# Performance work log

Measured on AMD Instinct MI355X. Metric: run time of the kernel, lower is better.

The kernel has to match this reference:

```python
import jax
import jax.numpy as jnp
from jax import lax

D_MODEL = 2048
BATCH = 16
SEQ = 256
DEPTH = 2
DEC_BATCH = 8
DEC_SEQ = 4096
PAST_LEN = 512

GRID_W = 64
HEAD_DIM = 128
A_HEADS = 8
A_KV_HEADS = 2
A_GROUP = A_HEADS // A_KV_HEADS
A_WIDTH = A_HEADS * HEAD_DIM
A_KV_WIDTH = A_KV_HEADS * HEAD_DIM
WINDOW = 128
ATT_BLOCK = 128
ROPE_THETA = 10000.0
MASK_VALUE = -1e30
B_HEADS = 4
B_DK = 128
B_DV = 128
B_KEY_WIDTH = B_HEADS * B_DK
B_WIDTH = B_HEADS * B_DV
B_CHUNK = 32
C_GROUPS = 4
C_CHUNK = 128
C_WIDTH = D_MODEL // 4
C_GROUP_DIM = C_WIDTH // C_GROUPS
MIX_WIDTH = A_WIDTH + B_WIDTH + C_WIDTH
IN_SIZES = (A_WIDTH, A_KV_WIDTH, A_KV_WIDTH, A_WIDTH,
            B_KEY_WIDTH, B_KEY_WIDTH, B_KEY_WIDTH, B_WIDTH, B_WIDTH,
            C_WIDTH, C_WIDTH, C_WIDTH)
IN_COLS = 2 * A_WIDTH + 2 * A_KV_WIDTH + 3 * B_KEY_WIDTH + 2 * B_WIDTH + 3 * C_WIDTH
EPS = 1e-6


def rms_norm(x, g):
    xf = x.astype(jnp.float32)
    y = xf * lax.rsqrt(jnp.mean(xf * xf, axis=-1, keepdims=True) + EPS)
    return (y * g.astype(jnp.float32)).astype(x.dtype)


def layer_norm(x, g, b):
    xf = x.astype(jnp.float32)
    xc = xf - jnp.mean(xf, axis=-1, keepdims=True)
    y = xc * lax.rsqrt(jnp.mean(xc * xc, axis=-1, keepdims=True) + EPS)
    return (y * g.astype(jnp.float32) + b.astype(jnp.float32)).astype(x.dtype)


def adaln(cvec, w, b):
    m = jax.nn.silu(cvec) @ w + b
    return jnp.split(m, 3, axis=-1)


def split_proj(p):
    parts, start = [], 0
    for size in IN_SIZES:
        parts.append(p[..., start:start + size])
        start += size
    return parts


def axial_rope_tables(T):
    n_rows = T // GRID_W
    row = jnp.repeat(jnp.arange(n_rows), GRID_W).astype(jnp.float32)
    col = jnp.tile(jnp.arange(GRID_W), n_rows).astype(jnp.float32)
    half = HEAD_DIM // 2
    freq = ROPE_THETA ** (-jnp.arange(0, half, 2, dtype=jnp.float32) / half)
    ang = jnp.concatenate([row[:, None] * freq, col[:, None] * freq], axis=-1)
    return jnp.cos(ang), jnp.sin(ang)


def apply_axial_rope(x, cos, sin):
    T = x.shape[1]
    q4 = HEAD_DIM // 4
    xf = x.astype(jnp.float32).reshape(x.shape[:-1] + (2, 2, q4))
    x1 = xf[..., 0, :]
    x2 = xf[..., 1, :]
    cs = cos.reshape(T, 2, q4)[None, :, None]
    sn = sin.reshape(T, 2, q4)[None, :, None]
    out = jnp.stack([x1 * cs - x2 * sn, x2 * cs + x1 * sn], axis=-2)
    return out.reshape(x.shape).astype(x.dtype)


def sink_attend(qb, keys, vals, mask, sink):
    f32 = jnp.float32
    s = jnp.einsum('bhgqd,bhkd->bhgqk', qb.astype(f32), keys.astype(f32)) * (HEAD_DIM ** -0.5)
    if mask is not None:
        s = jnp.where(mask, s, MASK_VALUE)
    sk = sink.astype(f32).reshape(A_KV_HEADS, A_GROUP)[None, :, :, None, None]
    m = jnp.maximum(jnp.max(s, axis=-1, keepdims=True), sk)
    p = jnp.exp(s - m)
    denom = jnp.sum(p, axis=-1, keepdims=True) + jnp.exp(sk - m)
    out = jnp.einsum('bhgqk,bhkd->bhgqd', p / denom, vals.astype(f32))
    return out.astype(qb.dtype)


def query_blocks(q):
    Bn, T = q.shape[:2]
    return q.reshape(Bn, T // ATT_BLOCK, ATT_BLOCK, A_KV_HEADS, A_GROUP, HEAD_DIM).transpose(1, 0, 3, 4, 2, 5)


def merge_blocks(o, Bn, T):
    return o.transpose(1, 0, 4, 2, 3, 5).reshape(Bn, T, A_WIDTH)


def ctx_attention(q, k, v, sink):
    Bn, L = q.shape[:2]
    out = lax.map(lambda qi: sink_attend(qi, k, v, None, sink), query_blocks(q))
    return merge_blocks(out, Bn, L)


def latent_attention(q, k, v, k_ctx, v_ctx, sink):
    Bn, T = q.shape[:2]
    nblk = T // ATT_BLOCK
    Lc = k_ctx.shape[2]
    pad = ((0, 0), (0, 0), (ATT_BLOCK, ATT_BLOCK), (0, 0))
    kp = jnp.pad(k, pad)
    vp = jnp.pad(v, pad)
    q_off = jnp.arange(ATT_BLOCK)
    k_off = jnp.arange(3 * ATT_BLOCK) - ATT_BLOCK
    band = jnp.abs(k_off[None, :] - q_off[:, None]) <= WINDOW
    ctx_mask = jnp.ones((ATT_BLOCK, Lc), dtype=bool)
    k_ctx = k_ctx.astype(k.dtype)
    v_ctx = v_ctx.astype(v.dtype)

    def block(args):
        j, qi = args
        kb = lax.dynamic_slice_in_dim(kp, j * ATT_BLOCK, 3 * ATT_BLOCK, axis=2)
        vb = lax.dynamic_slice_in_dim(vp, j * ATT_BLOCK, 3 * ATT_BLOCK, axis=2)
        kpos = j * ATT_BLOCK + k_off
        valid = band & ((kpos >= 0) & (kpos < T))[None, :]
        keys = jnp.concatenate([kb, k_ctx], axis=2)
        vals = jnp.concatenate([vb, v_ctx], axis=2)
        mask = jnp.concatenate([valid, ctx_mask], axis=1)
        return sink_attend(qi, keys, vals, mask, sink)

    out = lax.map(block, (jnp.arange(nblk), query_blocks(q)))
    return merge_blocks(out, Bn, T)


def qkv_heads(aq, ak, av, qg, kg, rope):
    Bn, T = aq.shape[:2]
    q = rms_norm(aq.reshape(Bn, T, A_HEADS, HEAD_DIM), qg)
    k = rms_norm(ak.reshape(Bn, T, A_KV_HEADS, HEAD_DIM), kg)
    if rope is not None:
        q = apply_axial_rope(q, *rope)
        k = apply_axial_rope(k, *rope)
    v = av.reshape(Bn, T, A_KV_HEADS, HEAD_DIM)
    return q, k.transpose(0, 2, 1, 3), v.transpose(0, 2, 1, 3)


def hgrn_scan(q, k, v, logf, s0):
    Bn, T = q.shape[:2]
    nC = T // B_CHUNK

    def to_chunks(a):
        return a.reshape(Bn, nC, B_CHUNK, B_HEADS, a.shape[-1]).transpose(1, 0, 3, 2, 4)

    causal = jnp.tril(jnp.ones((B_CHUNK, B_CHUNK), dtype=bool))

    def step(S, xs):
        qc, kc, vc, lfc = xs
        b = jnp.cumsum(lfc, axis=-2)
        qe = qc * jnp.exp(b)
        ke = kc * jnp.exp(-b)
        att = jnp.where(causal, jnp.einsum('bhtd,bhsd->bhts', qe, ke), 0.0)
        o = jnp.einsum('bhtd,bhdv->bhtv', qe, S) + jnp.einsum('bhts,bhsv->bhtv', att, vc)
        b_last = b[..., -1:, :]
        S = jnp.exp(b_last)[..., 0, :, None] * S + jnp.einsum('bhsd,bhsv->bhdv', kc * jnp.exp(b_last - b), vc)
        return S, o

    s_end, o = lax.scan(step, s0, (to_chunks(q), to_chunks(k), to_chunks(v), to_chunks(logf)))
    o = o.transpose(1, 0, 3, 2, 4).reshape(Bn, T, B_HEADS, B_DV)
    return o, s_end


def hgrn_mixer(bq, bff, bfb, bi, bg, lb, norm_g, s0_f, s0_b):
    f32 = jnp.float32
    Bn, T = bq.shape[:2]

    def heads(a, d):
        return a.astype(f32).reshape(Bn, T, B_HEADS, d)

    q = jax.nn.silu(heads(bq, B_DK))
    v = heads(bi, B_DV)
    lbh = lb.astype(f32).reshape(2, B_HEADS, B_DK)

    def gates(z, lbd):
        logf = jax.nn.log_sigmoid(z) + jnp.log1p(lbd * jnp.exp(-z))
        return logf, (1.0 - lbd) * jax.nn.sigmoid(-z)

    lf_f, k_f = gates(heads(bff, B_DK), lbh[0])
    lf_b, k_b = gates(heads(bfb, B_DK), lbh[1])
    o_f, s_f = hgrn_scan(q, k_f, v, lf_f, s0_f.astype(f32))

    def rev(a):
        return jnp.flip(a, axis=1)

    o_b, s_b = hgrn_scan(rev(q), rev(k_b), rev(v), rev(lf_b), s0_b.astype(f32))
    o = rms_norm(o_f + rev(o_b), norm_g).reshape(Bn, T, B_WIDTH)
    return o.astype(bg.dtype) * jax.nn.silu(bg), s_f, s_b


def sgu_mixer(cu, cv, cg, ln_g, ln_b, w_s, b_s):
    Bn, T = cu.shape[:2]
    vn = layer_norm(cv, ln_g, ln_b).reshape(Bn, T // C_CHUNK, C_CHUNK, C_GROUPS, C_GROUP_DIM)
    s = jnp.einsum('gpq,bnqgc->bnpgc', w_s, vn) + jnp.transpose(b_s)[None, None, :, :, None]
    return cu * s.reshape(Bn, T, C_WIDTH) * jax.nn.silu(cg)


def layer_step(x, cvec, p, rope, attend, s0_f, s0_b):
    norm_g, w_ada, b_ada, w_in, qg, kg, lb, hg, lng, lnb, ws, bs, w_out = p
    shift, scale, gate = adaln(cvec, w_ada, b_ada)
    h = rms_norm(x, norm_g) * (1.0 + scale) + shift
    aq, ak, av, ag, bq, bff, bfb, bi, bg, cu, cv, cg = split_proj(h @ w_in)
    q, k, v = qkv_heads(aq, ak, av, qg, kg, rope)
    a_out = attend(q, k, v) * jax.nn.silu(ag)
    b_out, s_f, s_b = hgrn_mixer(bq, bff, bfb, bi, bg, lb, hg, s0_f, s0_b)
    c_out = sgu_mixer(cu, cv, cg, lng, lnb, ws, bs)
    y = jnp.concatenate([a_out, b_out, c_out], axis=-1) @ w_out
    return x + gate * y, k, v, s_f, s_b


def setup_inputs(seed: int = 0) -> dict:
    key = jax.random.key(seed)
    ks = jax.random.split(key, 21)

    def n(k, s):
        return jax.random.normal(k, s, jnp.float32)

    return {
        'x_prompt': n(ks[0], (BATCH, SEQ, D_MODEL)),
        'x_sample': n(ks[1], (DEC_BATCH, DEC_SEQ, D_MODEL)),
        'cache_k': n(ks[2], (DEC_BATCH, DEPTH, A_KV_HEADS, PAST_LEN, HEAD_DIM)),
        'cache_v': n(ks[3], (DEC_BATCH, DEPTH, A_KV_HEADS, PAST_LEN, HEAD_DIM)),
        'state_hgrn': 0.3 * n(ks[4], (DEC_BATCH, DEPTH, 2, B_HEADS, B_DK, B_DV)),
        'c': n(ks[5], (DEC_BATCH, D_MODEL)),
        'c_ctx': n(ks[6], (D_MODEL,)),
        'norm_g': 1.0 + 0.05 * n(ks[7], (DEPTH, D_MODEL)),
        'w_ada': (0.2 * D_MODEL ** -0.5) * n(ks[8], (DEPTH, D_MODEL, 3 * D_MODEL)),
        'b_ada': 0.02 * n(ks[9], (DEPTH, 3 * D_MODEL)),
        'w_in': (D_MODEL ** -0.5) * n(ks[10], (DEPTH, D_MODEL, IN_COLS)),
        'q_norm_g': 1.0 + 0.05 * n(ks[11], (DEPTH, HEAD_DIM)),
        'k_norm_g': 1.0 + 0.05 * n(ks[12], (DEPTH, HEAD_DIM)),
        'attn_sink': 0.5 * n(ks[13], (DEPTH, A_HEADS)),
        'hgrn_lb': n(ks[14], (DEPTH, 2, B_KEY_WIDTH)),
# ... rest of the reference not shown
```

## Files before the change

kernel.hip:

```cpp
#include <hip/hip_runtime.h>
#include <hip/hip_cooperative_groups.h>
#include <cstdio>
#include <cstdint>
namespace cg = cooperative_groups;
namespace pg8 {
#define PG8_LAS __attribute__((address_space(3)))
typedef unsigned short bf16_t;
typedef short bf16x8 __attribute__((ext_vector_type(8)));
typedef float f32x4 __attribute__((ext_vector_type(4)));
typedef unsigned u32x4 __attribute__((ext_vector_type(4)));
constexpr int BM = 256, BK = 64, HALF = 128, HTB = HALF * BK * 2  , STAGE_BYTES = 8 * HTB, NXCD = 8, WGM = 4;

__host__ __device__ __forceinline__ int lds_byte(int r, int c) { const int st = (r >> 4) * 2 + (c >> 5), rr = r & 15, cc = c & 31, ob = rr * 64 + cc * 2; return st * 1024 + (ob ^ (((ob >> 9) & 1) << 5)); }
__host__ __device__ __forceinline__ void stage_rc(int b, int& R, int& C) { const int st = b / 1024, sb = b % 1024, swz = sb ^ (((sb >> 9) & 1) << 5); R = (st >> 1) * 16 + swz / 64; C = (st & 1) * 32 + (swz % 64) / 2; }
__host__ __device__ __forceinline__ int perm32(int rho) { const int n = rho >> 4, i = rho & 15; return 8 * (i >> 2) + 4 * n + (i & 3); }

struct Unit { int pm, pn; };
struct Gemm { const bf16_t* A; const bf16_t* Bt; int M, N, K; };

struct StaticOrder {
    int nM, nN, nwg, G, c;
    __host__ __device__ void init(int M, int N, int G_, int c_) { nM = M / BM; nN = N / BM; nwg = nM * nN; G = G_; c = c_; }
    __host__ __device__ bool next(int i, Unit& u) const {
        const long L = (long)i * G + c; if (L >= nwg) return false;
// ... 126 lines not shown
            PG8_LDB(B1, 1, 1); PG8_STAGE(PG8_SB(1, 0), b3, voffB);
            PG8_BAR; PG8_WAIT_L(0); PG8_MMA(0, 1, At, B1); PG8_BAR;
            PG8_LDA(At, 1, 1); PG8_STAGE(PG8_SA(1, 0), a3, voffA);
            PG8_BAR; PG8_WAIT_L(0); PG8_MMA(1, 0, At, B0); PG8_BAR; PG8_SCHED;
            PG8_STAGE(PG8_SB(1, 1), b3 + hstep, voffB);
            PG8_WAIT_V(6); PG8_BAR; PG8_MMA(1, 1, At, B1); PG8_BAR;
            }
        }
        if constexpr (ALIGN_EPI) { if (wr == 0) PG8_BAR; }
        if constexpr (!Epi::AFTER_DRAIN) { E(acc, cur, wr, wc, fr, fq); S.done(cur); }
        if (!has_next) break;
#pragma unroll
        for (int a = 0; a < 2; ++a)
#pragma unroll
            for (int b = 0; b < 2; ++b)
#pragma unroll
                for (int m = 0; m < 4; ++m)
#pragma unroll
                    for (int n = 0; n < 2; ++n) acc[a][b][m][n] = (f32x4){0.f, 0.f, 0.f, 0.f};
        cur = nxt; cA = nA; cB = nB; ++ui;
        if constexpr (ALIGN_EPI) { if (wr == 1) PG8_BAR; }
    }
    PG8_WAIT_V(0);
    if constexpr (!ALIGN_EPI) { if (wr == 0) PG8_BAR; }
    PG8_BAR;
    if constexpr (Epi::AFTER_DRAIN) { E.fused(acc, cur, wr, wc, fr, fq, lds, wid, lane); S.done(cur); }
#undef PG8_SA
#undef PG8_SB
#undef PG8_STAGE
#undef PG8_LDA
#undef PG8_LDB
#undef PG8_MMA
#undef PG8_WAIT_V
#undef PG8_WAIT_L
#undef PG8_BAR
#undef PG8_SCHED
}
}

typedef unsigned short bf16;
typedef float f32x4 __attribute__((ext_vector_type(4)));
typedef short bf16x8 __attribute__((ext_vector_type(8)));
typedef short bf16x4 __attribute__((ext_vector_type(4)));
typedef unsigned u32x4 __attribute__((ext_vector_type(4)));
typedef unsigned u32x2 __attribute__((ext_vector_type(2)));
typedef float f32x2_t __attribute__((ext_vector_type(2)));
typedef __bf16 bf16x2_t __attribute__((ext_vector_type(2)));

constexpr int DM = 2048, NCTX_ROWS = 4096, M_ROWS = 36864, NP = 6656, NMOD = 6144;
constexpr int C_AQ = 0, C_AK = 1024, C_AV = 1280, C_AG = 1536, C_BQ = 2560, C_BFF = 3072, C_BFB = 3584, C_BI = 4096, C_BG = 4608, C_CU = 5120, C_CV = 5632, C_CG = 6144;
constexpr size_t MiB = 1u << 20;
constexpr size_t WS_CTL = 0, WS_ROPE = 4096, WS_MOD = 32768, WS_WIN = 1 * MiB, WS_WOUT = 53 * MiB, WS_H = 70 * MiB, WS_P = 214 * MiB, WS_O = 682 * MiB, WS_SLOC = 826 * MiB, WS_DLOG = 858 * MiB, WS_KC = 859 * MiB, WS_VCT = 863 * MiB, WS_END = 867 * MiB;
constexpr size_t OUT_Y = 0, OUT_K = 75497472, OUT_V = 77594624, OUT_S = 79691776;
constexpr int LDS_BYTES = 147456, LDS_BCAST = 147456 - 64;
constexpr float EPSN = 1e-6f, LOG2E = 1.4426950408889634f;
constexpr int N_HL = 256, N_AL = 1024, N_AC = 128, N_HC = 64, N_SG = 288;

struct Prm {
    const float *x_prompt, *x_sample, *cache_k, *cache_v, *state, *c, *c_ctx, *norm_g, *w_ada, *b_ada, *w_in, *qg, *kg, *sink, *hlb, *hg, *lng, *lnb, *sgw, *sgb, *w_out;
    float* out; unsigned char* ws;
};

__device__ __forceinline__ float bf2f(unsigned u) { return __builtin_bit_cast(float, u << 16); }
__device__ __forceinline__ unsigned cvtpk(float lo, float hi) { f32x2_t v = {lo, hi}; bf16x2_t b = __builtin_convertvector(v, bf16x2_t); return __builtin_bit_cast(unsigned, b); }
__device__ __forceinline__ unsigned short f2bf1(float f) { return (unsigned short)(cvtpk(f, 0.f) & 0xffffu); }
__device__ __forceinline__ void unpack8(u32x4 v, float* o) {
    o[0] = bf2f(v.x & 0xffffu); o[1] = __builtin_bit_cast(float, v.x & 0xffff0000u); o[2] = bf2f(v.y & 0xffffu); o[3] = __builtin_bit_cast(float, v.y & 0xffff0000u);
    o[4] = bf2f(v.z & 0xffffu); o[5] = __builtin_bit_cast(float, v.z & 0xffff0000u); o[6] = bf2f(v.w & 0xffffu); o[7] = __builtin_bit_cast(float, v.w & 0xffff0000u);
}
__device__ __forceinline__ u32x4 pack8(const float* x) { u32x4 r; r.x = cvtpk(x[0], x[1]); r.y = cvtpk(x[2], x[3]); r.z = cvtpk(x[4], x[5]); r.w = cvtpk(x[6], x[7]); return r; }
__device__ __forceinline__ bf16x8 pack8f(f32x4 a, f32x4 b) { u32x4 r; r.x = cvtpk(a[0], a[1]); r.y = cvtpk(a[2], a[3]); r.z = cvtpk(b[0], b[1]); r.w = cvtpk(b[2], b[3]); return __builtin_bit_cast(bf16x8, r); }
__device__ __forceinline__ bf16x8 ld_perm(const bf16* p) {
    u32x2 a = *(const u32x2*)p, b = *(const u32x2*)(p + 16); u32x4 r; r.x = a.x; r.y = a.y; r.z = b.x; r.w = b.y; return __builtin_bit_cast(bf16x8, r);
}
__device__ __forceinline__ int perm32(int k) { return ((k & 12) << 1) + (k & 3) + ((k & 16) >> 2); }
__device__ __forceinline__ float silu_f(float x) { return x * __builtin_amdgcn_rcpf(1.f + __expf(-x)); }
template <int M> __device__ __forceinline__ float shx(float v, int lane) {
    if constexpr (M < 32) return __builtin_bit_cast(float, __builtin_amdgcn_ds_swizzle(__builtin_bit_cast(int, v), (M << 10) | 0x1f));
    else return __builtin_bit_cast(float, __builtin_amdgcn_ds_bpermute((lane ^ 32) << 2, __builtin_bit_cast(int, v)));
}
__device__ __forceinline__ f32x4 mfma16(bf16x8 a, bf16x8 b, f32x4 c) { return __builtin_amdgcn_mfma_f32_16x16x32_bf16(a, b, c, 0, 0, 0); }
__device__ __forceinline__ const float* xrow_ptr(const float* xp, const float* xs, int m) { return m < NCTX_ROWS ? xp + (size_t)m * DM : xs + (size_t)(m - NCTX_ROWS) * DM; }
__device__ __forceinline__ int mod_index(int m) { return m < NCTX_ROWS ? 0 : 1 + ((m - NCTX_ROWS) >> 12); }

__device__ __forceinline__ void transpose_item(const float* W, int K, int N, bf16* WT, float* scr, int item, int lane) {
    const int nblk = N / 32, kb = item / nblk, nb = item % nblk, k0 = 64 * kb, n0 = 32 * nb;
    float tv[32];
#pragma unroll
    for (int i = 0; i < 32; ++i) tv[i] = W[(size_t)(k0 + 2 * i + (lane >> 5)) * N + n0 + (lane & 31)];
#pragma unroll
    for (int i = 0; i < 32; ++i) scr[(2 * i + (lane >> 5)) * 33 + (lane & 31)] = tv[i];
    __builtin_amdgcn_s_waitcnt(0); __builtin_amdgcn_wave_barrier();
    const int c = lane & 7;
#pragma unroll
    for (int j = 0; j < 4; ++j) { const int n = (lane >> 3) + 8 * j; const float* s = scr + (8 * c) * 33 + n;
        u32x4 o; o.x = cvtpk(s[0 * 33], s[1 * 33]); o.y = cvtpk(s[2 * 33], s[3 * 33]); o.z = cvtpk(s[4 * 33], s[5 * 33]); o.w = cvtpk(s[6 * 33], s[7 * 33]);
        *(u32x4*)(WT + (size_t)(n0 + n) * K + k0 + 8 * c) = o; }
    __builtin_amdgcn_s_waitcnt(0); __builtin_amdgcn_wave_barrier();
}

__device__ __forceinline__ void phase0(const Prm& p, unsigned char* lds) {
    int tid_ = threadIdx.x; asm volatile("" : "+v"(tid_)); const int tid = tid_, lane = tid & 63, w = tid >> 6, G = gridDim.x;
    float* mod = (float*)(p.ws + WS_MOD);
    for (int g = blockIdx.x; g < 192; g += G) {
        float* sc = (float*)lds; float* red = (float*)(lds + 73728);
        __syncthreads();
        for (int e = tid; e < 9 * 2048; e += 512) { const int j = e >> 11, k = e & 2047; const float v = j == 0 ? p.c_ctx[k] : p.c[(j - 1) * 2048 + k]; sc[e] = silu_f(v); }
// ... 123 lines not shown
    const size_t cbase = ((((size_t)b * 2 + l) * 2 + kvh) * 8) * 8192;
    u32x4 rA0, rA1, rA2, rA3;
#define AT_KP0(j) (lat ? q0 - 128 + 64 * (i_lo + (j)) : 64 * (j))
#define AT_LOAD(j, r0, r1, r2, r3) do { if ((j) < nloc) { const int kp0_ = AT_KP0(j); \
            const bf16* ks_ = P + (size_t)(rowbase + kp0_ + ki8) * NP + C_AK + kvh * 128 + d1; r0 = *(const u32x4*)ks_; r1 = *(const u32x4*)(ks_ + 32); \
            const bf16* vs_ = P + (size_t)(rowbase + kp0_ + (tid & 63)) * NP + C_AV + kvh * 128 + (tid >> 6) * 16; r2 = *(const u32x4*)vs_; r3 = *(const u32x4*)(vs_ + 8); } \
        else { const size_t o_ = cbase + (size_t)((j) - nloc) * 8192 + tid * 8; r0 = *(const u32x4*)(Kc + o_); r1 = *(const u32x4*)(Kc + o_ + 4096); r2 = *(const u32x4*)(Vct + o_); r3 = *(const u32x4*)(Vct + o_ + 4096); } } while (0)
#define AT_WRITE(j, Ks, Vt, r0, r1, r2, r3) do { if ((j) < nloc) { const int kp0_ = AT_KP0(j); const int t_ = kp0_ + ki8, pos_ = ax ? (t_ & 63) : (t_ >> 6); \
            float cs_[8], sn_[8], x1_[8], x2_[8]; \
            _Pragma("unroll") for (int i = 0; i < 8; ++i) { const float a_ = (float)pos_ * AT_FREQ(i); cs_[i] = __cosf(a_); sn_[i] = __sinf(a_); } \
            unpack8(r0, x1_); unpack8(r1, x2_); qk_norm_rope(x1_, x2_, kg, d1, lat, cs_, sn_, 1.f); \
            *(u32x4*)((Ks) + ki8 * 136 + d1) = pack8(x1_); *(u32x4*)((Ks) + ki8 * 136 + d1 + 32) = pack8(x2_); \
            if (!lat && (j) == qb) { int tz_ = t_ * 128 + d1; asm volatile("" : "+v"(tz_)); float* ko = p.out + OUT_K + ((((size_t)b * 2 + l) * 2 + kvh) * 256) * 128 + tz_; \
                *(f32x4*)ko = (f32x4){x1_[0], x1_[1], x1_[2], x1_[3]}; *(f32x4*)(ko + 4) = (f32x4){x1_[4], x1_[5], x1_[6], x1_[7]}; \
                *(f32x4*)(ko + 32) = (f32x4){x2_[0], x2_[1], x2_[2], x2_[3]}; *(f32x4*)(ko + 36) = (f32x4){x2_[4], x2_[5], x2_[6], x2_[7]}; } \
            const int kiv_ = tid & 63, dg_ = tid >> 6; float v_[16]; unpack8(r2, v_); unpack8(r3, v_ + 8); \
            const int kpos_ = (kiv_ & 32) + perm32(kiv_ & 31); \
            _Pragma("unroll") for (int i = 0; i < 16; ++i) (Vt)[(dg_ * 16 + i) * 72 + kpos_] = f2bf1(v_[i]); \
            if (!lat && (j) == qb) { int kz_ = (kp0_ + kiv_) * 128 + dg_ * 16; asm volatile("" : "+v"(kz_)); float* vo = p.out + OUT_V + ((((size_t)b * 2 + l) * 2 + kvh) * 256) * 128 + kz_; \
                _Pragma("unroll") for (int i = 0; i < 4; ++i) *(f32x4*)(vo + 4 * i) = (f32x4){v_[4 * i], v_[4 * i + 1], v_[4 * i + 2], v_[4 * i + 3]}; } } \
        else { *(u32x4*)((Ks) + (tid >> 4) * 136 + (tid & 15) * 8) = r0; *(u32x4*)((Ks) + (32 + (tid >> 4)) * 136 + (tid & 15) * 8) = r1; \
            *(u32x4*)((Vt) + (tid >> 3) * 72 + (tid & 7) * 8) = r2; *(u32x4*)((Vt) + (64 + (tid >> 3)) * 72 + (tid & 7) * 8) = r3; } } while (0)
    __syncthreads();
    AT_LOAD(0, rA0, rA1, rA2, rA3);
    {
        const int t = q0 + ki8, pos = ax ? (t & 63) : (t >> 6);
        float cs[8], sn[8];
#pragma unroll
        for (int i = 0; i < 8; ++i) { const float a = (float)pos * AT_FREQ(i); cs[i] = __cosf(a); sn[i] = __sinf(a); }
#pragma unroll
        for (int g = 0; g < 4; ++g) {
            const bf16* src = P + (size_t)(rowbase + t) * NP + C_AQ + (kvh * 4 + g) * 128 + d1;
            float x1[8], x2[8]; unpack8(__builtin_nontemporal_load((const u32x4*)src), x1); unpack8(__builtin_nontemporal_load((const u32x4*)(src + 32)), x2);
            qk_norm_rope(x1, x2, qg, d1, lat, cs, sn, 0.08838834764831845f * LOG2E);
            *(u32x4*)(Qs + (g * 64 + ki8) * 136 + d1) = pack8(x1); *(u32x4*)(Qs + (g * 64 + ki8) * 136 + d1 + 32) = pack8(x2);
        }
    }
    AT_WRITE(0, (bf16*)lds, (bf16*)lds + 8704, rA0, rA1, rA2, rA3);
    if (1 < nb) AT_LOAD(1, rA0, rA1, rA2, rA3);
    __syncthreads();
    const int g = w >> 1, qh = w & 1, head = kvh * 4 + g;
    bf16x8 qfr[2][4];
    {   const bf16* Qw = Qs + (g * 64 + qh * 32 + fr) * 136 + q4 * 8;
#pragma unroll
        for (int ks = 0; ks < 4; ++ks) { qfr[0][ks] = *(const bf16x8*)(Qw + ks * 32); qfr[1][ks] = *(const bf16x8*)(Qw + 16 * 136 + ks * 32); } }
    if (1 < nb) AT_WRITE(1, (bf16*)lds + 17920, (bf16*)lds + 17920 + 8704, rA0, rA1, rA2, rA3);
    __syncthreads();
    f32x4 O[8][2];
#pragma unroll
    for (int dt = 0; dt < 8; ++dt) { O[dt][0] = (f32x4){0.f, 0.f, 0.f, 0.f}; O[dt][1] = (f32x4){0.f, 0.f, 0.f, 0.f}; }
    const float sk = p.sink[l * 8 + head] * LOG2E;
    const float nsk = -sk; float lsum[2] = {q4 == 0 ? 1.f : 0.f, q4 == 0 ? 1.f : 0.f};
#define AT_COMPUTE(j, KsP, VtP) do { const bf16* Ks = (KsP); const bf16* Vt = (VtP); \
        __builtin_amdgcn_s_setprio(1); \
        f32x4 sT[4][2]; \
_Pragma("unroll") \
        for (int mt = 0; mt < 4; ++mt) { sT[mt][0] = (f32x4){nsk, nsk, nsk, nsk}; sT[mt][1] = (f32x4){nsk, nsk, nsk, nsk}; } \
_Pragma("unroll") \
        for (int ks = 0; ks < 4; ++ks) { const bf16x8 q0f = qfr[0][ks], q1f = qfr[1][ks]; \
_Pragma("unroll") \
            for (int mt = 0; mt < 4; ++mt) { const bf16x8 kf = *(const bf16x8*)(Ks + (mt * 16 + fr) * 136 + ks * 32 + q4 * 8); \
                sT[mt][0] = mfma16(kf, q0f, sT[mt][0]); sT[mt][1] = mfma16(kf, q1f, sT[mt][1]); } } \
        if (lat && j < nloc && (i_lo + j == 0 || i_lo + j == 4)) { const int kp0 = AT_KP0(j); \
_Pragma("unroll") \
            for (int mt = 0; mt < 4; ++mt) \
_Pragma("unroll") \
                for (int nt = 0; nt < 2; ++nt) \
_Pragma("unroll") \
                    for (int i = 0; i < 4; ++i) { const int kpos = kp0 + mt * 16 + q4 * 4 + i, qpos = q0 + qh * 32 + nt * 16 + fr; const int dd = kpos - qpos; \
                        if (dd > 128 || dd < -128) sT[mt][nt][i] = -1e30f; } \
        } \
        bf16x8 pf[2][2]; \
_Pragma("unroll") \
        for (int nt = 0; nt < 2; ++nt) { \
            float ps = 0.f; \
_Pragma("unroll") \
            for (int mt = 0; mt < 4; ++mt) \
_Pragma("unroll") \
                for (int i = 0; i < 4; ++i) { const float pv = __builtin_amdgcn_exp2f(sT[mt][nt][i]); sT[mt][nt][i] = pv; ps += pv; } \
            lsum[nt] += ps; \
            pf[nt][0] = pack8f(sT[0][nt], sT[1][nt]); pf[nt][1] = pack8f(sT[2][nt], sT[3][nt]); \
        } \
_Pragma("unroll") \
        for (int kk = 0; kk < 2; ++kk) \
_Pragma("unroll") \
            for (int dt = 0; dt < 8; ++dt) { const bf16x8 vf = *(const bf16x8*)(Vt + (dt * 16 + fr) * 72 + 32 * kk + q4 * 8); \
                O[dt][0] = mfma16(vf, pf[0][kk], O[dt][0]); O[dt][1] = mfma16(vf, pf[1][kk], O[dt][1]); } \
        __builtin_amdgcn_s_setprio(0); \
    } while (0)
    for (int jj = 0; jj < nb; jj += 2) {
        const int pp = (jj >> 1) & 1;
        bf16* c0 = (bf16*)(lds + (2 * pp) * 35840); bf16* c1 = c0 + 17920; bf16* n0 = (bf16*)(lds + (2 - 2 * pp) * 35840); bf16* n1 = n0 + 17920;
        if (jj + 2 < nb) AT_LOAD(jj + 2, rA0, rA1, rA2, rA3);
        AT_COMPUTE(jj, c0, c0 + 8704);
        if (jj + 2 < nb) AT_WRITE(jj + 2, n0, n0 + 8704, rA0, rA1, rA2, rA3);
        if (jj + 1 < nb) {
            if (jj + 3 < nb) AT_LOAD(jj + 3, rA0, rA1, rA2, rA3);
            AT_COMPUTE((jj + 1), c1, c1 + 8704);
            if (jj + 3 < nb) AT_WRITE(jj + 3, n1, n1 + 8704, rA0, rA1, rA2, rA3);
        }
        __syncthreads();
    }
#undef AT_COMPUTE
#undef AT_KP0
#undef AT_FREQ
#undef AT_LOAD
#undef AT_WRITE
#pragma unroll
    for (int nt = 0; nt < 2; ++nt) {
        float lt = lsum[nt]; lt += shx<16>(lt, 0); lt += shx<32>(lt, lane);
        const float inv = __builtin_amdgcn_rcpf(lt);
        const int row = rowbase + q0 + qh * 32 + nt * 16 + fr;
#pragma unroll
        for (int dt = 0; dt < 8; ++dt) { const int d = dt * 16 + q4 * 4;
            const u32x2 gv = __builtin_nontemporal_load((const u32x2*)(P + (size_t)row * NP + C_AG + head * 128 + d));
            const float g0 = bf2f(gv.x & 0xffffu), g1 = __builtin_bit_cast(float, gv.x & 0xffff0000u), g2 = bf2f(gv.y & 0xffffu), g3 = __builtin_bit_cast(float, gv.y & 0xffff0000u);
            u32x2 o; o.x = cvtpk(O[dt][nt][0] * inv * silu_f(g0), O[dt][nt][1] * inv * silu_f(g1)); o.y = cvtpk(O[dt][nt][2] * inv * silu_f(g2), O[dt][nt][3] * inv * silu_f(g3));
            *(u32x2*)(MIX + (size_t)row * DM + head * 128 + d) = o; }
    }
}

__device__ __forceinline__ float rcp_f(float x) { return __builtin_amdgcn_rcpf(x); }
__device__ __forceinline__ void hgrn_item(const Prm& p, int l, int s, int h, int seg, int mode, unsigned char* lds) {
    int tid_ = threadIdx.x; asm volatile("" : "+v"(tid_)); const int tid = tid_, lane = tid & 63, w = tid >> 6, fr = lane & 15, q4 = lane >> 4;
    const bool lat = mode != 0, do_out = mode != 1; const int b = lat ? s - 16 : s, T = lat ? 4096 : 256, rowbase = lat ? NCTX_ROWS + b * 4096 : b * 256, nCh = lat ? 16 : 8;
    const bf16* P = (const bf16*)(p.ws + WS_P); bf16* MIX = (bf16*)(p.ws + WS_H); bf16* Ob = (bf16*)(p.ws + WS_O);
    const int dir = w >> 2, sl = w & 3, dtid = tid & 255, d = dtid & 127, th = dtid >> 7;
    const int sseg = lat ? ((dir && mode == 2) ? 7 - seg : seg) : 0, c0 = sseg * 16;
    unsigned char* L = lds + dir * 65536;
    const bf16* rawZ = (const bf16*)L; const bf16* rawQ = (const bf16*)(L + 8192); const bf16* rawV = (const bf16*)(L + 16384);
    bf16* qe = (bf16*)(L + 24576); bf16* ke = (bf16*)(L + 33280); bf16* kdT = (bf16*)(L + 41984); bf16* vT = (bf16*)(L + 52224); float* eb = (float*)(L + 62464); float* tot = (float*)(L + 62976);
    float lb = 0.f;
    if (l == 1) { const float x0 = p.hlb[(0 * 2 + dir) * 512 + h * 128 + d], x1 = p.hlb[(1 * 2 + dir) * 512 + h * 128 + d]; lb = rcp_f(1.f + __expf(x0 - x1)); }
    const float omlb = 1.f - lb;
    unsigned* dep = (unsigned*)(p.ws + WS_CTL) + 256 + (l * 32 + b * 4 + h);
    if (mode == 2) {
        if (w == 0) { if (lane == 0) { while (__hip_atomic_load(dep, __ATOMIC_RELAXED, __HIP_MEMORY_SCOPE_AGENT) < 7u) __builtin_amdgcn_s_sleep(8); }
            __builtin_amdgcn_fence(__ATOMIC_ACQUIRE, "agent"); }
        __syncthreads();
    }
    f32x4 S[8][2];
// ... 103 lines not shown
#pragma unroll
            for (int tt = 0; tt < 2; ++tt) { const int t = tt * 16 + fr, r = dir ? 31 - t : t; bf16* ob_ = Od + (size_t)(crow0 + r) * 512 + h * 128 + sl * 32 + q4 * 4;
#pragma unroll
                for (int nn = 0; nn < 2; ++nn) { u32x2 ov; ov.x = cvtpk(o[tt][nn][0], o[tt][nn][1]); ov.y = cvtpk(o[tt][nn][2], o[tt][nn][3]); *(u32x2*)(ob_ + nn * 16) = ov; } }
        }
        if (cc + 2 < nCh) HG_LOAD(c + 2);
#pragma unroll
        for (int dm = 0; dm < 8; ++dm) { const bf16x8 kdf = *(const bf16x8*)(kdT + (dm * 16 + fr) * 40 + q4 * 8); const f32x4 e4 = *(const f32x4*)(eb + dm * 16 + q4 * 4);
            S[dm][0] = mfma16(kdf, vf[0], S[dm][0] * e4); S[dm][1] = mfma16(kdf, vf[1], S[dm][1] * e4); }
    }
#undef HG_LOAD
#undef HG_STORE
    if (mode != 2) {
        float* so = (mode == 0 ? p.out + OUT_S + sbase : sloc + (size_t)sseg * 16384) + q4 * 512 + soff; asm volatile("" : "+v"(so));
#pragma unroll
        for (int dm = 0; dm < 8; ++dm)
#pragma unroll
            for (int nn = 0; nn < 2; ++nn)
#pragma unroll
                for (int i = 0; i < 4; ++i) __hip_atomic_store(so + (dm * 16 + i) * 128 + nn * 16, S[dm][nn][i], __ATOMIC_RELAXED, __HIP_MEMORY_SCOPE_AGENT);
        if (mode == 1 && th == 0) __hip_atomic_store(dlg + sseg * 128 + d, dacc, __ATOMIC_RELAXED, __HIP_MEMORY_SCOPE_AGENT);
        if (mode == 1) { asm volatile("s_waitcnt vmcnt(0)" ::: "memory"); __syncthreads(); if (tid == 0) __hip_atomic_fetch_add(dep, 1u, __ATOMIC_RELAXED, __HIP_MEMORY_SCOPE_AGENT); }
    }
    if (do_out) {
        asm volatile("s_waitcnt vmcnt(0)" ::: "memory");
        __syncthreads();
        const int rr = tid >> 4, part = tid & 15; const float* hg = p.hg + l * 128 + part * 8;
        float hgv[8];
#pragma unroll
        for (int i = 0; i < 8; ++i) hgv[i] = hg[i];
        const int r0 = rowbase + (lat ? seg * 512 : 0), nIt = lat ? 4 : 2;
        for (int it = 0; it < nIt; ++it) {
            u32x4 af4[4], bf4[4], gt4[4];
#pragma unroll
            for (int k = 0; k < 4; ++k) { const int row = r0 + it * 128 + k * 32 + rr; const bf16* a = Ob + (size_t)row * 512 + h * 128 + part * 8;
                af4[k] = __builtin_nontemporal_load((const u32x4*)a); bf4[k] = __builtin_nontemporal_load((const u32x4*)(a + (size_t)M_ROWS * 512));
                gt4[k] = __builtin_nontemporal_load((const u32x4*)(P + (size_t)row * NP + C_BG + h * 128 + part * 8)); }
#pragma unroll
            for (int k = 0; k < 4; ++k) { const int row = r0 + it * 128 + k * 32 + rr;
                float ov[8], ob8[8]; unpack8(af4[k], ov); unpack8(bf4[k], ob8);
#pragma unroll
                for (int i = 0; i < 8; ++i) ov[i] += ob8[i];
                float ss = 0.f;
#pragma unroll
                for (int i = 0; i < 8; ++i) ss += ov[i] * ov[i];
                ss += shx<1>(ss, 0); ss += shx<2>(ss, 0); ss += shx<4>(ss, 0); ss += shx<8>(ss, 0);
                const float rstd = rsqrtf(ss * (1.f / 128.f) + EPSN);
                float gt[8]; unpack8(gt4[k], gt);
#pragma unroll
                for (int i = 0; i < 8; ++i) ov[i] = ov[i] * rstd * hgv[i] * (gt[i] * rcp_f(1.f + __expf(-gt[i])));
                *(u32x4*)(MIX + (size_t)row * DM + 1024 + h * 128 + part * 8) = pack8(ov); }
        }
    }
}

__device__ __forceinline__ void sgu_item(const Prm& p, int l, int n, unsigned char* lds) {
    int tid_ = threadIdx.x; asm volatile("" : "+v"(tid_)); const int tid = tid_, lane = tid & 63, w = tid >> 6, fr = lane & 15, q4 = lane >> 4;
    const bf16* P = (const bf16*)(p.ws + WS_P); bf16* MIX = (bf16*)(p.ws + WS_H);
    const int row0 = n * 128;
    float* stats = (float*)lds; bf16* vnT = (bf16*)(lds + 1024);
    __syncthreads();
    {   const int q = tid >> 2, part = tid & 3; const bf16* src = P + (size_t)(row0 + q) * NP + C_CV + part * 128;
        float s = 0.f, ss = 0.f;
#pragma unroll
        for (int i = 0; i < 16; ++i) { float v[8]; unpack8(*(const u32x4*)(src + 8 * i), v);
#pragma unroll
            for (int k = 0; k < 8; ++k) { s += v[k]; ss += v[k] * v[k]; } }
        s += shx<1>(s, 0); s += shx<2>(s, 0); ss += shx<1>(ss, 0); ss += shx<2>(ss, 0);
        const float mean = s * (1.f / 512.f), var = fmaxf(ss * (1.f / 512.f) - mean * mean, 0.f);
        if (part == 0) { stats[2 * q] = mean; stats[2 * q + 1] = rsqrtf(var + EPSN); } }
    __syncthreads();
    const int qp = tid >> 3, cp = tid & 7;
    const float m0 = stats[4 * qp], r0s = stats[4 * qp + 1], m1 = stats[4 * qp + 2], r1s = stats[4 * qp + 3];
    const int prow = row0 + w * 16 + fr;
    for (int g = 0; g < 4; ++g) {
        {   const bf16* s0 = P + (size_t)(row0 + 2 * qp) * NP + C_CV + g * 128 + cp * 16;
            float a[16], bq[16]; unpack8(*(const u32x4*)s0, a); unpack8(*(const u32x4*)(s0 + 8), a + 8); unpack8(*(const u32x4*)(s0 + NP), bq); unpack8(*(const u32x4*)(s0 + NP + 8), bq + 8);
            const float* gp = p.lng + l * 512 + g * 128 + cp * 16; const float* bp = p.lnb + l * 512 + g * 128 + cp * 16;
#pragma unroll
            for (int k = 0; k < 4; ++k) { const f32x4 gv = *(const f32x4*)(gp + 4 * k), bv = *(const f32x4*)(bp + 4 * k);
#pragma unroll
                for (int i = 0; i < 4; ++i) { const int c = 4 * k + i;
                    *(unsigned*)(vnT + (cp * 16 + c) * 136 + 2 * qp) = cvtpk((a[c] - m0) * r0s * gv[i] + bv[i], (bq[c] - m1) * r1s * gv[i] + bv[i]); } } }
        __syncthreads();
        bf16x8 wf[4];
        {   const float* wsrc = p.sgw + (((size_t)l * 4 + g) * 128 + w * 16 + fr) * 128 + q4 * 8;
#pragma unroll
            for (int ks = 0; ks < 4; ++ks) { const f32x4 a = *(const f32x4*)(wsrc + ks * 32), bq = *(const f32x4*)(wsrc + ks * 32 + 4); wf[ks] = pack8f(a, bq); } }
        const float bsv = p.sgb[((size_t)l * 4 + g) * 128 + w * 16 + fr];
        const bf16* pr = P + (size_t)prow * NP + g * 128 + q4 * 4;
        u32x2 uu[8], gg[8];
#pragma unroll
        for (int nt = 0; nt < 8; ++nt) { uu[nt] = *(const u32x2*)(pr + C_CU + nt * 16); gg[nt] = *(const u32x2*)(pr + C_CG + nt * 16); }
#pragma unroll
        for (int nt = 0; nt < 8; ++nt) { f32x4 acc = (f32x4){0.f, 0.f, 0.f, 0.f};
#pragma unroll
            for (int ks = 0; ks < 4; ++ks) acc = mfma16(*(const bf16x8*)(vnT + (nt * 16 + fr) * 136 + ks * 32 + q4 * 8), wf[ks], acc);
            const float u0 = bf2f(uu[nt].x & 0xffffu), u1 = __builtin_bit_cast(float, uu[nt].x & 0xffff0000u), u2 = bf2f(uu[nt].y & 0xffffu), u3 = __builtin_bit_cast(float, uu[nt].y & 0xffff0000u);
            const float g0 = bf2f(gg[nt].x & 0xffffu), g1 = __builtin_bit_cast(float, gg[nt].x & 0xffff0000u), g2 = bf2f(gg[nt].y & 0xffffu), g3 = __builtin_bit_cast(float, gg[nt].y & 0xffff0000u);
            u32x2 o; o.x = cvtpk(u0 * (acc[0] + bsv) * silu_f(g0), u1 * (acc[1] + bsv) * silu_f(g1)); o.y = cvtpk(u2 * (acc[2] + bsv) * silu_f(g2), u3 * (acc[3] + bsv) * silu_f(g3));
            *(u32x2*)(MIX + (size_t)prow * DM + 1536 + g * 128 + nt * 16 + q4 * 4) = o; }
        __syncthreads();
    }
}

#define LAS __attribute__((address_space(3)))
// ... 36 lines not shown
    nloc = mine > 0u ? mine : 1u; nx = cnt > 0u ? cnt : 1u;
}

__device__ __forceinline__ void xcd_barrier(const XcdBarrier& b) {
    asm volatile("s_waitcnt vmcnt(0)" ::: "memory");
    __syncthreads();
    if (threadIdx.x == 0) {
        unsigned* bar = b.bar;
        __builtin_amdgcn_s_waitcnt(0);
        unsigned nloc = b.st[0], nx = b.st[1];
        if (nloc == 0u) { xcd_barrier_complete(bar, b.x, nloc, nx); b.st[0] = nloc; b.st[1] = nx; }
        const unsigned old = xb_add(&bar[XB_XSUB(b.x)], 1u);
        const unsigned gen = old / nloc;
        if (old + 1u == (gen + 1u) * nloc) {
            __builtin_amdgcn_fence(__ATOMIC_RELEASE, "agent");
            asm volatile("s_waitcnt vmcnt(0)" ::: "memory");
            const unsigned og = xb_add(&bar[XB_TOP], 1u);
            const unsigned tg = og / nx;
            if (og + 1u == (tg + 1u) * nx) xb_add(&bar[XB_TOPGEN], 1u);
            else XB_SPIN(xb_ld(&bar[XB_TOPGEN]) == tg, bar);
            __builtin_amdgcn_fence(__ATOMIC_ACQUIRE, "agent");
            xb_add(&bar[XB_XGEN(b.x)], 1u);
            asm volatile("s_waitcnt vmcnt(0)" ::: "memory");
        } else {
            XB_SPIN(xb_ld(&bar[XB_XGEN(b.x)]) == gen, bar);
            __builtin_amdgcn_fence(__ATOMIC_ACQUIRE, "agent");
            asm volatile("s_waitcnt vmcnt(0)" ::: "memory");
        }
    }
    __syncthreads();
}

__device__ __forceinline__ unsigned char* g_lds_base() { extern __shared__ __attribute__((aligned(16))) unsigned char lds_[]; return lds_; }
__device__ __forceinline__ void phase_mix(const Prm& p, int l, unsigned char* lds) {
    volatile int* bw = (volatile int*)(lds + LDS_BCAST);
    constexpr int E0 = 28, E1 = E0 + 8, E2 = E1 + 128, E3 = E2 + 32, E4 = E3 + 16, E5 = E4 + 36;
    const int x0 = (int)(xb_xcc_id() & 7u);
    for (int kq = 0; kq < 8; ++kq) {
        const int x = (x0 + kq) & 7;
        unsigned* ctr = (unsigned*)(p.ws + WS_CTL) + 1024 + 64 * (l * 8 + x);
        for (;;) {
            __syncthreads();
            if (threadIdx.x == 0) *bw = (int)atomicAdd(ctr, 1u);
            __syncthreads();
            int it = __builtin_amdgcn_readfirstlane(*bw);
            if (it >= E5) break;
            int type, a0, a1 = 0, a2 = 0, a3 = 0;
            if (it < E0) { type = 0; a0 = 16 + x; a1 = it / 7; a2 = it - a1 * 7; a3 = 1; }
            else if (it < E1) { it -= E0; type = 0; a0 = 2 * x + (it >> 2); a1 = it & 3; a3 = 0; }
            else if (it < E2) { it -= E1; type = 1; a0 = x; a1 = it >> 6; a2 = it & 63; }
            else if (it < E3) { it -= E2; type = 0; a0 = 16 + x; a1 = it >> 3; a2 = it & 7; a3 = 2; }
            else if (it < E4) { it -= E3; type = 2; a0 = 2 * x + (it >> 3); a1 = (it >> 2) & 1; a2 = it & 3; }
            else { type = 3; a0 = x * 36 + (it - E4); }
            if (type == 0) hgrn_item(p, l, a0, a1, a2, a3, lds);
            else if (type == 3) sgu_item(p, l, a0, lds);
            else attn_item(p, l, type == 1, a0, a1, a2, lds);
        }
    }
}

__global__ void __launch_bounds__(512) fwd_mega(Prm p) {
    extern __shared__ __attribute__((aligned(16))) unsigned char lds[];
    cg::grid_group grid = cg::this_grid();
    volatile LAS unsigned* xst = (volatile LAS unsigned*)((LAS unsigned char*)lds + LDS_BCAST + 16);
    if (threadIdx.x < 2) xst[threadIdx.x] = 0u;
    __syncthreads();
    (void)xcd_barrier_post((unsigned*)(p.ws + WS_CTL) + 2048, xst);
#define GRID_BAR() do { XcdBarrier b_; b_.bar = (unsigned*)(p.ws + WS_CTL) + 2048; b_.x = xb_xcc_id(); b_.st = (volatile LAS unsigned*)((LAS unsigned char*)g_lds_base() + LDS_BCAST + 16); xcd_barrier(b_); } while (0)
    phase0(p, lds);
    grid.sync();
#pragma unroll 1
    for (int l_ = 0; l_ < 2; ++l_) {
        int l = l_; asm volatile("" : "+s"(l));
        const float* xp = l == 0 ? p.x_prompt : p.out; const float* xs = l == 0 ? p.x_sample : p.out + (size_t)NCTX_ROWS * DM;
        phase_norm(p, l, xp, xs);
        GRID_BAR();
        {   pg8::Gemm g{(const pg8::bf16_t*)(p.ws + WS_H), (const pg8::bf16_t*)(p.ws + WS_WIN) + (size_t)l * NP * 2048, M_ROWS, NP, 2048};
            pg8::StaticOrder S; S.init(M_ROWS, NP, (int)gridDim.x, (int)blockIdx.x);
            pg8::EpiBf16<0> E{(pg8::bf16_t*)(p.ws + WS_P), NP, nullptr, 0, 0, 1.f};
            pg8::gemm_phase<pg8::EpiBf16<0>, pg8::StaticOrder, true, true>((PG8_LAS unsigned char*)lds, g, S, E); }
        GRID_BAR();
        phase_mix(p, l, lds);
        GRID_BAR();
        {   pg8::Gemm g{(const pg8::bf16_t*)(p.ws + WS_H), (const pg8::bf16_t*)(p.ws + WS_WOUT) + (size_t)l * 2048 * 2048, M_ROWS, 2048, 2048};
            pg8::StaticOrder S; S.init(M_ROWS, 2048, (int)gridDim.x, (int)blockIdx.x);
            EpiResid E{xp, xs, p.out, (const float*)(p.ws + WS_MOD) + (size_t)l * 9 * NMOD};
            pg8::gemm_phase<EpiResid, pg8::StaticOrder, true, true>((PG8_LAS unsigned char*)lds, g, S, E); }
        if (l == 0) GRID_BAR();
    }
}

extern "C" void kernel_launch(void* const* d_in, const int* in_sizes, int n_in, void* d_out, int out_size, void* d_ws, size_t ws_size, hipStream_t stream) {
    static int grid = 0;
    if (grid == 0) {
        if (n_in != 21 || ws_size < WS_END) { fprintf(stderr, "kernel_launch: unexpected n_in %d / ws_size %zu\n", n_in, ws_size); grid = -1; return; }
        int dev = 0, cus = 0, per_cu = 0;
        hipGetDevice(&dev); hipDeviceGetAttribute(&cus, hipDeviceAttributeMultiprocessorCount, dev);
        if (hipFuncSetAttribute((const void*)fwd_mega, hipFuncAttributeMaxDynamicSharedMemorySize, LDS_BYTES) != hipSuccess) { fprintf(stderr, "kernel_launch: hipFuncSetAttribute failed\n"); grid = -1; return; }
        if (hipOccupancyMaxActiveBlocksPerMultiprocessor(&per_cu, (const void*)fwd_mega, 512, LDS_BYTES) != hipSuccess || per_cu < 1) { fprintf(stderr, "kernel_launch: occupancy query %d\n", per_cu); per_cu = 1; }
        (void)hipGetLastError();
        grid = cus * 1;
    }
    if (grid < 0) return;
    hipMemsetAsync((char*)d_ws + WS_CTL, 0, 32768, stream);
    Prm p{};
    const float** pp = (const float**)&p;
    for (int i = 0; i < 21; ++i) pp[i] = (const float*)d_in[i];
// ... 6 lines not shown
```

Baseline: 3.708 ms.

## Add dedicated pipelined HGRN2 phase-A chunk-state kernel with double-buffered LDS staging

Adds a specialised item for the latent HGRN2 phase-A work: it computes the local segment state over 16 chunks, double-buffers global-to-LDS loads of the forget and input columns, and overlaps gate preparation for the next chunk with the MFMA accumulation of the current one. The scheduler routes these items to the new routine instead of the generic hgrn_item. It also drops the s_setprio bracketing around the attention compute and moves the LDS broadcast slot past the main 144 KiB region, which adds 256 bytes of LDS. The intent is to hide global-load latency in the recurrence state build, at the cost of more LDS use and possible changes to the wave priority balance in attention.

```diff
diff --git a/kernel.hip b/kernel.hip
--- a/kernel.hip
+++ b/kernel.hip
@@ -202,7 +202,7 @@
 constexpr size_t MiB = 1u << 20;
 constexpr size_t WS_CTL = 0, WS_ROPE = 4096, WS_MOD = 32768, WS_WIN = 1 * MiB, WS_WOUT = 53 * MiB, WS_H = 70 * MiB, WS_P = 214 * MiB, WS_O = 682 * MiB, WS_SLOC = 826 * MiB, WS_DLOG = 858 * MiB, WS_KC = 859 * MiB, WS_VCT = 863 * MiB, WS_END = 867 * MiB;
 constexpr size_t OUT_Y = 0, OUT_K = 75497472, OUT_V = 77594624, OUT_S = 79691776;
-constexpr int LDS_BYTES = 147456, LDS_BCAST = 147456 - 64;
+constexpr int LDS_BYTES = 147456 + 256, LDS_BCAST = 147456;
 constexpr float EPSN = 1e-6f, LOG2E = 1.4426950408889634f;
 constexpr int N_HL = 256, N_AL = 1024, N_AC = 128, N_HC = 64, N_SG = 288;
 
@@ -432,7 +432,6 @@
     const float sk = p.sink[l * 8 + head] * LOG2E;
     const float nsk = -sk; float lsum[2] = {q4 == 0 ? 1.f : 0.f, q4 == 0 ? 1.f : 0.f};
 #define AT_COMPUTE(j, KsP, VtP) do { const bf16* Ks = (KsP); const bf16* Vt = (VtP); \
-        __builtin_amdgcn_s_setprio(1); \
         f32x4 sT[4][2]; \
 _Pragma("unroll") \
         for (int mt = 0; mt < 4; ++mt) { sT[mt][0] = (f32x4){nsk, nsk, nsk, nsk}; sT[mt][1] = (f32x4){nsk, nsk, nsk, nsk}; } \
@@ -466,7 +465,6 @@
 _Pragma("unroll") \
             for (int dt = 0; dt < 8; ++dt) { const bf16x8 vf = *(const bf16x8*)(Vt + (dt * 16 + fr) * 72 + 32 * kk + q4 * 8); \
                 O[dt][0] = mfma16(vf, pf[0][kk], O[dt][0]); O[dt][1] = mfma16(vf, pf[1][kk], O[dt][1]); } \
-        __builtin_amdgcn_s_setprio(0); \
     } while (0)
     for (int jj = 0; jj < nb; jj += 2) {
         const int pp = (jj >> 1) & 1;
@@ -676,6 +674,77 @@
                 *(u32x4*)(MIX + (size_t)row * DM + 1024 + h * 128 + part * 8) = pack8(ov); }
         }
     }
+}
+
+__device__ __forceinline__ void hgrnA_item(const Prm& p, int l, int s, int h, int seg, unsigned char* lds) {
+    int tid_ = threadIdx.x; asm volatile("" : "+v"(tid_)); const int tid = tid_, lane = tid & 63, w = tid >> 6, fr = lane & 15, q4 = lane >> 4;
+    const int b = s - 16, rowbase = NCTX_ROWS + b * 4096, T = 4096;
+    const bf16* P = (const bf16*)(p.ws + WS_P);
+    const int dir = w >> 2, sl = w & 3, dtid = tid & 255, col = dtid & 127; const bool zthr = dir ? dtid >= 128 : dtid < 128;
+    const int c0 = seg * 16;
+    unsigned char* L = lds + dir * 73728;
+    float lb = 0.f;
+    if (l == 1) { const float x0 = p.hlb[(0 * 2 + dir) * 512 + h * 128 + col], x1 = p.hlb[(1 * 2 + dir) * 512 + h * 128 + col]; lb = rcp_f(1.f + __expf(x0 - x1)); }
+    const float omlb = 1.f - lb;
+    f32x4 S[8][2];
+#pragma unroll
+    for (int dm = 0; dm < 8; ++dm) { S[dm][0] = (f32x4){0.f, 0.f, 0.f, 0.f}; S[dm][1] = (f32x4){0.f, 0.f, 0.f, 0.f}; }
+    const int zc0 = (dir ? C_BFB : C_BFF) + h * 128, vc0 = C_BI + h * 128;
+    const int ur = dtid >> 4, uc = (dtid & 15) * 8;
+    u32x4 pre[4];
+#define HA_ROW0(k) (rowbase + (dir ? T - 32 * ((c0 + 15 - (k)) + 1) : 32 * (c0 + 15 - (k))))
+#define HA_LOAD(k) do { const int cr_ = HA_ROW0(k); _Pragma("unroll") for (int x = 0; x < 2; ++x) { const bf16* pr_ = P + (size_t)(cr_ + ur + 16 * x) * NP + uc; \
+        pre[x] = *(const u32x4*)(pr_ + zc0); pre[2 + x] = *(const u32x4*)(pr_ + vc0); } } while (0)
+#define HA_STORE(buf) do { unsigned char* R_ = L + (buf) * 16384; _Pragma("unroll") for (int x = 0; x < 2; ++x) { const int o_ = (ur + 16 * x) * 128 + uc; \
+        *(u32x4*)(R_ + 2 * o_) = pre[x]; *(u32x4*)(R_ + 8192 + 2 * o_) = pre[2 + x]; } } while (0)
+    float G = 1.f;
+#define HA_PREP(k) do { const bf16* rz_ = (const bf16*)(L + ((k) & 1) * 16384); const bf16* rv_ = rz_ + 4096; bf16* kdT_ = (bf16*)(L + 32768 + ((k) & 1) * 20480); bf16* vT_ = kdT_ + 5120; \
+        if (zthr) { _Pragma("unroll") for (int g8 = 0; g8 < 4; ++g8) { float kd_[8]; \
+                _Pragma("unroll") for (int x = 0; x < 8; ++x) { const int st_ = g8 * 8 + x, r_ = dir ? st_ : 31 - st_;     \
+                    float z_ = bf2f(rz_[r_ * 128 + col]); z_ = fminf(fmaxf(z_, -60.f), 60.f); const float e_ = __expf(-z_), sg_ = rcp_f(1.f + e_); \
+                    kd_[x] = omlb * (e_ * sg_) * G; G *= lb + omlb * sg_; } \
+                u32x4 w_; if (dir) { w_.x = cvtpk(kd_[0], kd_[1]); w_.y = cvtpk(kd_[2], kd_[3]); w_.z = cvtpk(kd_[4], kd_[5]); w_.w = cvtpk(kd_[6], kd_[7]); } \
+                else { w_.x = cvtpk(kd_[7], kd_[6]); w_.y = cvtpk(kd_[5], kd_[4]); w_.z = cvtpk(kd_[3], kd_[2]); w_.w = cvtpk(kd_[1], kd_[0]); } \
+                *(u32x4*)(kdT_ + col * 40 + (dir ? g8 * 8 : 24 - g8 * 8)) = w_; } } \
+        else { _Pragma("unroll") for (int g8 = 0; g8 < 4; ++g8) { u32x4 w_; \
+                w_.x = (unsigned)rv_[(g8 * 8 + 0) * 128 + col] | ((unsigned)rv_[(g8 * 8 + 1) * 128 + col] << 16); w_.y = (unsigned)rv_[(g8 * 8 + 2) * 128 + col] | ((unsigned)rv_[(g8 * 8 + 3) * 128 + col] << 16); \
+                w_.z = (unsigned)rv_[(g8 * 8 + 4) * 128 + col] | ((unsigned)rv_[(g8 * 8 + 5) * 128 + col] << 16); w_.w = (unsigned)rv_[(g8 * 8 + 6) * 128 + col] | ((unsigned)rv_[(g8 * 8 + 7) * 128 + col] << 16); \
+                *(u32x4*)(vT_ + col * 40 + g8 * 8) = w_; } } } while (0)
+    __syncthreads();
+    HA_LOAD(0); HA_STORE(0); HA_LOAD(1); HA_STORE(1);
+    __syncthreads();
+    HA_PREP(0);
+    __syncthreads();
+    for (int k = 0; k < 16; ++k) {
+        if (k + 2 < 16) HA_LOAD(k + 2);
+        if (k + 1 < 16) HA_PREP(k + 1);
+        {   const bf16* kdT_ = (const bf16*)(L + 32768 + (k & 1) * 20480); const bf16* vT_ = kdT_ + 5120;
+            bf16x8 vf[2];
+#pragma unroll
+            for (int nn = 0; nn < 2; ++nn) vf[nn] = *(const bf16x8*)(vT_ + (sl * 32 + nn * 16 + fr) * 40 + q4 * 8);
+#pragma unroll
+            for (int dm = 0; dm < 8; ++dm) { const bf16x8 kdf = *(const bf16x8*)(kdT_ + (dm * 16 + fr) * 40 + q4 * 8);
+                S[dm][0] = mfma16(kdf, vf[0], S[dm][0]); S[dm][1] = mfma16(kdf, vf[1], S[dm][1]); } }
+        if (k + 2 < 16) HA_STORE(k & 1);
+        __syncthreads();
+    }
+#undef HA_ROW0
+#undef HA_LOAD
+#undef HA_STORE
+#undef HA_PREP
+    const int sseg = seg;
+    float* sloc = (float*)(p.ws + WS_SLOC) + ((((size_t)b * 4 + h) * 2 + dir) * 8) * 16384;
+    float* dlg = (float*)(p.ws + WS_DLOG) + ((((size_t)b * 4 + h) * 2 + dir) * 8) * 128;
+    unsigned* dep = (unsigned*)(p.ws + WS_CTL) + 256 + (l * 32 + b * 4 + h);
+    {   float* so_ = sloc + (size_t)sseg * 16384 + q4 * 512 + sl * 32 + fr; asm volatile("" : "+v"(so_)); float* so = so_;
+#pragma unroll
+        for (int dm = 0; dm < 8; ++dm)
+#pragma unroll
+            for (int nn = 0; nn < 2; ++nn)
+#pragma unroll
+                for (int i = 0; i < 4; ++i) __hip_atomic_store(so + (dm * 16 + i) * 128 + nn * 16, S[dm][nn][i], __ATOMIC_RELAXED, __HIP_MEMORY_SCOPE_AGENT);
+        if (zthr) __hip_atomic_store(dlg + sseg * 128 + col, __log2f(G), __ATOMIC_RELAXED, __HIP_MEMORY_SCOPE_AGENT);
+        asm volatile("s_waitcnt vmcnt(0)" ::: "memory"); __syncthreads(); if (tid == 0) __hip_atomic_fetch_add(dep, 1u, __ATOMIC_RELAXED, __HIP_MEMORY_SCOPE_AGENT); }
 }
 
 __device__ __forceinline__ void sgu_item(const Prm& p, int l, int n, unsigned char* lds) {
@@ -818,7 +887,7 @@
             else if (it < E3) { it -= E2; type = 0; a0 = 16 + x; a1 = it >> 3; a2 = it & 7; a3 = 2; }
             else if (it < E4) { it -= E3; type = 2; a0 = 2 * x + (it >> 3); a1 = (it >> 2) & 1; a2 = it & 3; }
             else { type = 3; a0 = x * 36 + (it - E4); }
-            if (type == 0) hgrn_item(p, l, a0, a1, a2, a3, lds);
+            if (type == 0) { if (a3 == 1) hgrnA_item(p, l, a0, a1, a2, lds); else hgrn_item(p, l, a0, a1, a2, a3, lds); }
             else if (type == 3) sgu_item(p, l, a0, lds);
             else attn_item(p, l, type == 1, a0, a1, a2, lds);
         }
```

Result: no change. 3.672 ms (-1.0%).
